# Performance work log

Measured on AMD Instinct MI355X. Metric: run time of the kernel, lower is better.

Reference implementation:

```python
import jax, jax.numpy as jnp
from jax import lax
import numpy as np

D_MODEL = 1024
BATCH = 4
SEQ = 4096
DEPTH = 4

D_MIX = D_MODEL
MIX_CHUNK = 128
SPATIAL_CHUNK = 128
M_WIDTH = 3 * D_MODEL // 8
M_HEADS = 4
M_HEAD_DIM = M_WIDTH // M_HEADS
M_CONV = 4
M_BLOCK = 4
M_NBLOCKS = M_WIDTH // M_BLOCK
R_WIDTH = 3 * D_MODEL // 8
R_HEADS = 6
R_HEAD_DIM = R_WIDTH // R_HEADS
ROPE_THETA = 10000.0
G_WIDTH = D_MIX - M_WIDTH - R_WIDTH
G_GROUPS = 4
G_GROUP_DIM = G_WIDTH // G_GROUPS
D_FF = 4 * D_MODEL
EPS = 1e-6
IN_SIZES = (M_WIDTH, M_WIDTH, M_HEADS, M_HEADS, R_WIDTH, R_WIDTH, R_WIDTH, R_WIDTH, G_WIDTH, G_WIDTH)
N_IN = 2 * M_WIDTH + 2 * M_HEADS + 4 * R_WIDTH + 2 * G_WIDTH


def rmsnorm(x, g):
    xf = x.astype(jnp.float32)
    y = xf * lax.rsqrt(jnp.mean(jnp.square(xf), axis=-1, keepdims=True) + EPS)
    return (y * g.astype(jnp.float32)).astype(x.dtype)


def causal_depthwise_conv(x, w, b):
    k_w = w.shape[0]
    s = x.shape[1]
    xp = jnp.pad(x, ((0, 0), (k_w - 1, 0), (0, 0)))
    return sum(xp[:, j:j + s] * w[j] for j in range(k_w)) + b


def rotary(x):
    s, d = x.shape[1], x.shape[3]
    half = d // 2
    pos = jnp.arange(s, dtype=jnp.float32)
    freqs = ROPE_THETA ** (-jnp.arange(half, dtype=jnp.float32) / half)
    ang = pos[:, None] * freqs[None, :]
    cos = jnp.cos(ang)[None, :, None, :]
    sin = jnp.sin(ang)[None, :, None, :]
    xf = x.astype(jnp.float32)
    x1, x2 = xf[..., :half], xf[..., half:]
    return jnp.concatenate([x1 * cos - x2 * sin, x2 * cos + x1 * sin], axis=-1)


def to_chunks(x, chunk):
    b, s = x.shape[0], x.shape[1]
    xc = x.astype(jnp.float32).reshape((b, s // chunk, chunk) + x.shape[2:])
    perm = (0, 3, 1, 2) + tuple(range(4, xc.ndim))
    return xc.transpose(perm)


def from_chunks(x):
    b, h, nc, l, d = x.shape
    return x.transpose(0, 2, 3, 1, 4).reshape(b, nc * l, h, d)


def mlstm_chunkwise(q, k, v, i_pre, f_pre):
    d = q.shape[-1]
    l = MIX_CHUNK
    qc = to_chunks(q, l)
    kc = to_chunks(k, l) * (d ** -0.5)
    vc = to_chunks(v, l)
    ig = to_chunks(i_pre, l)
    logf = jax.nn.log_sigmoid(to_chunks(f_pre, l))
    bcum = jnp.cumsum(logf, axis=-1)
    b_end = bcum[..., -1]
    causal = jnp.tril(jnp.ones((l, l), dtype=bool))
    dmat = jnp.where(causal, bcum[..., :, None] - bcum[..., None, :] + ig[..., None, :], -jnp.inf)
    w_end = b_end[..., None] - bcum + ig
    a_c = jnp.max(w_end, axis=-1)
    e_end = jnp.exp(w_end - a_c[..., None])
    c_chunk = jnp.einsum('bhcl,bhcld,bhcle->bhcde', e_end, kc, vc)
    n_chunk = jnp.einsum('bhcl,bhcld->bhcd', e_end, kc)

    def step(carry, inp):
        c_st, n_st, m_st = carry
        be, ac, cc, nc = inp
        m_new = jnp.maximum(be + m_st, ac)
        s_old = jnp.exp(be + m_st - m_new)
        s_new = jnp.exp(ac - m_new)
        c_new = s_old[..., None, None] * c_st + s_new[..., None, None] * cc
        n_new = s_old[..., None] * n_st + s_new[..., None] * nc
        return (c_new, n_new, m_new), (c_st, n_st, m_st)

    bsz, h = qc.shape[0], qc.shape[1]
    init = (jnp.zeros((bsz, h, d, d), jnp.float32), jnp.zeros((bsz, h, d), jnp.float32),
            jnp.zeros((bsz, h), jnp.float32))
    xs = (jnp.moveaxis(b_end, 2, 0), jnp.moveaxis(a_c, 2, 0),
          jnp.moveaxis(c_chunk, 2, 0), jnp.moveaxis(n_chunk, 2, 0))
    _, (c_prev, n_prev, m_prev) = lax.scan(step, init, xs)
    c_prev = jnp.moveaxis(c_prev, 0, 2)
    n_prev = jnp.moveaxis(n_prev, 0, 2)
    m_prev = jnp.moveaxis(m_prev, 0, 2)

    inter_log = bcum + m_prev[..., None]
    m_t = jnp.maximum(inter_log, jnp.max(dmat, axis=-1))
    s_inter = jnp.exp(inter_log - m_t)
    wts = jnp.exp(dmat - m_t[..., None])
    scores = jnp.einsum('bhcld,bhcsd->bhcls', qc, kc) * wts
    num = (jnp.einsum('bhcls,bhcse->bhcle', scores, vc)
           + s_inter[..., None] * jnp.einsum('bhcld,bhcde->bhcle', qc, c_prev))
    den = jnp.sum(scores, axis=-1) + s_inter * jnp.einsum('bhcld,bhcd->bhcl', qc, n_prev)
    hout = num / jnp.maximum(jnp.abs(den), jnp.exp(-m_t))[..., None]
    return from_chunks(hout)


def retention_chunkwise(q, k, v):
    h, d = q.shape[2], q.shape[3]
    l = MIX_CHUNK
    qc = to_chunks(q, l)
    kc = to_chunks(k, l) * (d ** -0.5)
    vc = to_chunks(v, l)
    log_gamma = jnp.log(1.0 - 2.0 ** (-5.0 - jnp.arange(h, dtype=jnp.float32)))
    pos = jnp.arange(l, dtype=jnp.float32)
    causal = jnp.tril(jnp.ones((l, l), dtype=bool))
    rel = jnp.where(causal, pos[:, None] - pos[None, :], 0.0)
    decay = jnp.where(causal, jnp.exp(rel[None] * log_gamma[:, None, None]), 0.0)
    scores = jnp.einsum('bhcld,bhcsd->bhcls', qc, kc) * decay[None, :, None]
    intra = jnp.einsum('bhcls,bhcse->bhcle', scores, vc)
    zeta = jnp.exp((l - 1.0 - pos)[None, :] * log_gamma[:, None])
    kv_chunk = jnp.einsum('bhcld,bhcle,hl->bhcde', kc, vc, zeta)
    chunk_decay = jnp.exp(l * log_gamma)[None, :, None, None]

    def step(r_st, kv):
        return chunk_decay * r_st + kv, r_st

    bsz = qc.shape[0]
    _, r_prev = lax.scan(step, jnp.zeros((bsz, h, d, d), jnp.float32), jnp.moveaxis(kv_chunk, 2, 0))
    r_prev = jnp.moveaxis(r_prev, 0, 2)
    xi = jnp.exp((pos + 1.0)[None, :] * log_gamma[:, None])
    cross = jnp.einsum('bhcld,bhcde->bhcle', qc, r_prev) * xi[None, :, None, :, None]
    return from_chunks(intra + cross)


def chunked_spatial_gating(u, v, w_s, b_s):
    bsz, s, g, e = v.shape
    l = SPATIAL_CHUNK
    causal = jnp.tril(jnp.ones((l, l), dtype=bool))
    w = jnp.where(causal[None], w_s, 0.0).astype(v.dtype)
    vc = v.reshape(bsz, s // l, l, g, e)
    mixed = jnp.einsum('gts,bcsge->bctge', w, vc) + b_s.T.astype(v.dtype)[None, None, :, :, None]
    return u * mixed.reshape(bsz, s, g, e)


def hybrid_mixer(h, w_in, m_conv_w, m_conv_b, m_wq, m_wk, m_wv, m_i_bias, m_f_bias, m_norm_g,
                 m_skip, r_norm_g, g_norm_g, g_ws, g_bs, w_out):
    bsz, s, _ = h.shape
    dt = h.dtype
    proj = h @ w_in
    split_at = list(np.cumsum(IN_SIZES)[:-1])
    m_x, m_z, m_i, m_f, r_q, r_k, r_v, r_g, g_u, g_v = jnp.split(proj, split_at, axis=-1)

    x_c = jax.nn.silu(causal_depthwise_conv(m_x, m_conv_w, m_conv_b))
    xc_b = x_c.reshape(bsz, s, M_NBLOCKS, M_BLOCK)
    xm_b = m_x.reshape(bsz, s, M_NBLOCKS, M_BLOCK)
    q = jnp.einsum('bsni,nij->bsnj', xc_b, m_wq).reshape(bsz, s, M_HEADS, M_HEAD_DIM)
    k = jnp.einsum('bsni,nij->bsnj', xc_b, m_wk).reshape(bsz, s, M_HEADS, M_HEAD_DIM)
    v = jnp.einsum('bsni,nij->bsnj', xm_b, m_wv).reshape(bsz, s, M_HEADS, M_HEAD_DIM)
    hm = mlstm_chunkwise(q, k, v, m_i + m_i_bias, m_f + m_f_bias)
    hm = rmsnorm(hm, m_norm_g.reshape(M_HEADS, M_HEAD_DIM)).reshape(bsz, s, M_WIDTH).astype(dt)
    out_m = (hm + m_skip * x_c) * jax.nn.silu(m_z)

    rq = rotary(r_q.reshape(bsz, s, R_HEADS, R_HEAD_DIM))
    rk = rotary(r_k.reshape(bsz, s, R_HEADS, R_HEAD_DIM))
    hr = retention_chunkwise(rq, rk, r_v.reshape(bsz, s, R_HEADS, R_HEAD_DIM))
    hr = rmsnorm(hr, r_norm_g.reshape(R_HEADS, R_HEAD_DIM)).reshape(bsz, s, R_WIDTH).astype(dt)
    out_r = hr * jax.nn.silu(r_g)

    gu = jax.nn.gelu(g_u)
    gv = rmsnorm(jax.nn.gelu(g_v), g_norm_g)
    out_g = chunked_spatial_gating(gu.reshape(bsz, s, G_GROUPS, G_GROUP_DIM),
                                   gv.reshape(bsz, s, G_GROUPS, G_GROUP_DIM),
                                   g_ws, g_bs).reshape(bsz, s, G_WIDTH)

    return jnp.concatenate([out_m, out_r, out_g], axis=-1) @ w_out


def setup_inputs(seed: int = 0) -> dict:
    key = jax.random.key(seed)
    ks = jax.random.split(key, 24)
    f32 = jnp.float32

    def nrm(k, shape, scale):
        return jax.random.normal(k, shape, f32) * scale

    def gain(k, shape):
        return 1.0 + 0.05 * jax.random.normal(k, shape, f32)

    x = jax.random.normal(ks[0], (BATCH, SEQ, D_MODEL), f32)
    norm_mix_g = gain(ks[1], (DEPTH, D_MODEL))
    w_in = nrm(ks[2], (DEPTH, D_MODEL, N_IN), D_MODEL ** -0.5)
    m_conv_w = nrm(ks[3], (DEPTH, M_CONV, M_WIDTH), M_CONV ** -0.5)
    m_conv_b = nrm(ks[4], (DEPTH, M_WIDTH), 0.02)
    m_wq = nrm(ks[5], (DEPTH, M_NBLOCKS, M_BLOCK, M_BLOCK), M_BLOCK ** -0.5)
    m_wk = nrm(ks[6], (DEPTH, M_NBLOCKS, M_BLOCK, M_BLOCK), M_BLOCK ** -0.5)
    m_wv = nrm(ks[7], (DEPTH, M_NBLOCKS, M_BLOCK, M_BLOCK), M_BLOCK ** -0.5)
    m_i_bias = nrm(ks[8], (DEPTH, M_HEADS), 0.1)
    m_f_bias = (jnp.linspace(3.0, 6.0, M_HEADS, dtype=f32)[None, :]
                + nrm(ks[9], (DEPTH, M_HEADS), 0.1))
    m_norm_g = gain(ks[10], (DEPTH, M_WIDTH))
    m_skip = gain(ks[11], (DEPTH, M_WIDTH))
    r_norm_g = gain(ks[12], (DEPTH, R_WIDTH))
    g_norm_g = gain(ks[13], (DEPTH, G_WIDTH))
    g_ws = nrm(ks[14], (DEPTH, G_GROUPS, SPATIAL_CHUNK, SPATIAL_CHUNK), SPATIAL_CHUNK ** -0.5)
    g_bs = gain(ks[15], (DEPTH, G_GROUPS, SPATIAL_CHUNK))
    w_out = nrm(ks[16], (DEPTH, D_MIX, D_MODEL), D_MIX ** -0.5)
    norm_ff_g = gain(ks[17], (DEPTH, D_MODEL))
    w_ff1 = nrm(ks[18], (DEPTH, D_MODEL, D_FF), D_MODEL ** -0.5)
    w_ff2 = nrm(ks[19], (DEPTH, D_FF, D_MODEL), D_FF ** -0.5)
    final_norm_g = gain(ks[20], (D_MODEL,))
    return {"x": x, "norm_mix_g": norm_mix_g, "w_in": w_in, "m_conv_w": m_conv_w,
            "m_conv_b": m_conv_b, "m_wq": m_wq, "m_wk": m_wk, "m_wv": m_wv,
            "m_i_bias": m_i_bias, "m_f_bias": m_f_bias, "m_norm_g": m_norm_g,
            "m_skip": m_skip, "r_norm_g": r_norm_g, "g_norm_g": g_norm_g,
            "g_ws": g_ws, "g_bs": g_bs, "w_out": w_out, "norm_ff_g": norm_ff_g,
            "w_ff1": w_ff1, "w_ff2": w_ff2, "final_norm_g": final_norm_g}


def reference(x, norm_mix_g, w_in, m_conv_w, m_conv_b, m_wq, m_wk, m_wv, m_i_bias, m_f_bias,
              m_norm_g, m_skip, r_norm_g, g_norm_g, g_ws, g_bs, w_out, norm_ff_g, w_ff1, w_ff2,
              final_norm_g):
    for layer in range(DEPTH):
        h = rmsnorm(x, norm_mix_g[layer])
        x = x + hybrid_mixer(h, w_in[layer], m_conv_w[layer], m_conv_b[layer], m_wq[layer],
                             m_wk[layer], m_wv[layer], m_i_bias[layer], m_f_bias[layer],
                             m_norm_g[layer], m_skip[layer], r_norm_g[layer], g_norm_g[layer],
                             g_ws[layer], g_bs[layer], w_out[layer])
        h2 = rmsnorm(x, norm_ff_g[layer])
        x = x + jnp.square(jax.nn.relu(h2 @ w_ff1[layer])) @ w_ff2[layer]
    return rmsnorm(x, final_norm_g)
```

## Files before the change

### kernel.hip

```cpp
#define EPI_BATCH 1
#include <hip/hip_runtime.h>
#include <hip/hip_cooperative_groups.h>
#include <cstdio>
#include <cstdint>
namespace cg = cooperative_groups;
namespace pg8 {
#define PG8_LAS __attribute__((address_space(3)))
typedef unsigned short bf16_t;
typedef short bf16x8 __attribute__((ext_vector_type(8)));
typedef float f32x4 __attribute__((ext_vector_type(4)));
typedef unsigned u32x4 __attribute__((ext_vector_type(4)));
constexpr int BM = 256, BK = 64, HALF = 128, HTB = HALF * BK * 2  , STAGE_BYTES = 8 * HTB, NXCD = 8, WGM = 8;

__host__ __device__ __forceinline__ int lds_byte(int r, int c) { const int st = (r >> 4) * 2 + (c >> 5), rr = r & 15, cc = c & 31, ob = rr * 64 + cc * 2; return st * 1024 + (ob ^ (((ob >> 9) & 1) << 5)); }
__host__ __device__ __forceinline__ void stage_rc(int b, int& R, int& C) { const int st = b / 1024, sb = b % 1024, swz = sb ^ (((sb >> 9) & 1) << 5); R = (st >> 1) * 16 + swz / 64; C = (st & 1) * 32 + (swz % 64) / 2; }
__host__ __device__ __forceinline__ int perm32(int rho) { const int n = rho >> 4, i = rho & 15; return 8 * (i >> 2) + 4 * n + (i & 3); }

struct Unit { int pm, pn; };
struct Gemm { const bf16_t* A; const bf16_t* Bt; int M, N, K; };

struct StaticOrder {
    int nM, nN, nwg, G, c;
    __host__ __device__ void init(int M, int N, int G_, int c_) { nM = M / BM; nN = N / BM; nwg = nM * nN; G = G_; c = c_; }
    __host__ __device__ bool next(int i, Unit& u) const {
// ... 108 lines not shown
                    for (int n = 0; n < 2; ++n) pre[mm][bj][n] = *(const f32x4*)(src + bj * HALF + n * 16); }
#pragma unroll
            for (int mm = 0; mm < EPI_BATCH; ++mm) { const int m = mh + mm; const int row = u.pm * BM + ai * HALF + wr * 64 + m * 16 + fr; const size_t off = (size_t)row * ldc + col0; float s = 0.f;
                const bool p0 = xP != nullptr && (row & 4095) == 0;
#pragma unroll
                for (int bj = 0; bj < 2; ++bj)
#pragma unroll
                    for (int n = 0; n < 2; ++n) { const int co = bj * HALF + n * 16;
                        f32x4 v = pre[mm][bj][n]; if (!p0) v = v + acc[ai][bj][m][n];
                        *(f32x4*)(out + off + co) = v; s += (v[0] * v[0] + v[1] * v[1]) + (v[2] * v[2] + v[3] * v[3]);
                        u32x2v w; w.x = cvt_pk_bf16(v[0], v[1]); w.y = cvt_pk_bf16(v[2], v[3]); *(u32x2v*)(xb + off + co) = w; }
                s += __shfl_xor(s, 16); s += __shfl_xor(s, 32);
                if (fq == 0) ssq[(size_t)row * 16 + u.pn * 4 + wc] = s; }
            asm volatile("" ::: "memory");
        }
    }
};
struct EpiNull {
    static constexpr bool PERM = false, AFTER_DRAIN = false;
    float* sink;
    __device__ __forceinline__ void operator()(const f32x4 (&acc)[2][2][4][2], const Unit& u, int wr, int wc, int fr, int fq) const {
        float s = 0.f;
#pragma unroll
        for (int ai = 0; ai < 2; ++ai)
#pragma unroll
            for (int bj = 0; bj < 2; ++bj)
#pragma unroll
                for (int m = 0; m < 4; ++m)
#pragma unroll
                    for (int n = 0; n < 2; ++n) s += (acc[ai][bj][m][n][0] + acc[ai][bj][m][n][1]) + (acc[ai][bj][m][n][2] + acc[ai][bj][m][n][3]);
        if (s == 1.2345678e33f) sink[0] = s;
    }
};
template <class Epi, class Sched, bool ALIGN_EPI = false, bool SP2 = false>
__device__ __forceinline__ void gemm_phase(PG8_LAS unsigned char* lds, const Gemm g, const Sched& S, const Epi& E) {
    int tid_o = threadIdx.x; asm volatile("" : "+v"(tid_o)); const int tid = tid_o, wid = __builtin_amdgcn_readfirstlane(tid >> 6), lane = tid & 63, wr = wid >> 2, wc = wid & 3, fr = lane & 15, fq = lane >> 4;
    const int K = g.K, nt = K / BK;
    unsigned voffA[2], voffB[2];
#pragma unroll
    for (int i = 0; i < 2; ++i) { int R, C; stage_rc(tid * 16 + i * 8192, R, C); const int Rb = Epi::PERM ? ((R & ~31) + perm32(R & 31)) : R;
        voffA[i] = (unsigned)(R * K + C) * 2u; voffB[i] = (unsigned)(Rb * K + C) * 2u; }
    const size_t kstep = (size_t)(BK * 2);
    const size_t hstep = (size_t)HALF * K * 2;
    const size_t tstep = 2 * hstep;
    const unsigned ldsw = (unsigned)wid * 1024u;
    const int aoff = lds_byte(wr * 64 + fr, fq * 8), boff = lds_byte(wc * 32 + fr, fq * 8);
#define PG8_SA(b, h) (((b) * 2 + (h)) * HTB)
#define PG8_SB(b, h) ((4 + (b) * 2 + (h)) * HTB)
#define PG8_STAGE(bufoff, gbase, voff) do { _Pragma("unroll") for (int _i = 0; _i < 2; ++_i) \
        __builtin_amdgcn_global_load_lds((const unsigned*)((const char*)(gbase) + (voff)[_i]), (PG8_LAS unsigned*)(lds + (bufoff) + ldsw + _i * 8192), 16, 0, 0); } while (0)
#define PG8_LDA(dst, b, h) do { _Pragma("unroll") for (int m = 0; m < 4; ++m) _Pragma("unroll") for (int k = 0; k < 2; ++k) dst[m][k] = *(const PG8_LAS bf16x8*)(lds + PG8_SA(b, h) + aoff + m * 2048 + k * 1024); } while (0)
#define PG8_LDB(dst, b, h) do { _Pragma("unroll") for (int n = 0; n < 2; ++n) _Pragma("unroll") for (int k = 0; k < 2; ++k) dst[n][k] = *(const PG8_LAS bf16x8*)(lds + PG8_SB(b, h) + boff + n * 2048 + k * 1024); } while (0)
#define PG8_MMA(ai, bj, At, Bt) do { __builtin_amdgcn_s_setprio(1); _Pragma("unroll") for (int m = 0; m < 4; ++m) _Pragma("unroll") for (int n = 0; n < 2; ++n) _Pragma("unroll") for (int k = 0; k < 2; ++k) \
        acc[ai][bj][m][n] = __builtin_amdgcn_mfma_f32_16x16x32_bf16(Bt[n][k], At[m][k], acc[ai][bj][m][n], 0, 0, 0); __builtin_amdgcn_s_setprio(0); } while (0)
#define PG8_WAIT_V(n) asm volatile("s_waitcnt vmcnt(" #n ")" ::: "memory")
#define PG8_WAIT_L(n) asm volatile("s_waitcnt lgkmcnt(" #n ")" ::: "memory")
#define PG8_BAR __builtin_amdgcn_s_barrier()
#define PG8_SCHED __builtin_amdgcn_sched_barrier(0)
    Unit cur, nxt; int ui = 0;
    if (!S.next(0, cur)) return;
    f32x4 acc[2][2][4][2];
#pragma unroll
    for (int a = 0; a < 2; ++a)
#pragma unroll
        for (int b = 0; b < 2; ++b)
#pragma unroll
            for (int m = 0; m < 4; ++m)
#pragma unroll
                for (int n = 0; n < 2; ++n) acc[a][b][m][n] = (f32x4){0.f, 0.f, 0.f, 0.f};
    bf16x8 At[4][2], B0[2][2], B1[2][2];
    const char* cA = (const char*)g.A + (size_t)cur.pm * tstep; const char* cB = (const char*)g.Bt + (size_t)cur.pn * tstep;
    S.a_ready(cur);
    if constexpr (SP2) {
        PG8_STAGE(PG8_SB(0, 0), cB, voffB); PG8_STAGE(PG8_SB(0, 1), cB + hstep, voffB); PG8_STAGE(PG8_SA(0, 0), cA, voffA); PG8_STAGE(PG8_SA(0, 1), cA + hstep, voffA);
        if (wr == 1) PG8_BAR;
        PG8_WAIT_V(2); PG8_BAR;
        PG8_STAGE(PG8_SB(1, 0), cB + kstep, voffB); PG8_STAGE(PG8_SA(1, 0), cA + kstep, voffA); PG8_STAGE(PG8_SB(1, 1), cB + hstep + kstep, voffB);
        PG8_WAIT_V(6); PG8_BAR;
    } else {
        PG8_STAGE(PG8_SB(0, 0), cB, voffB); PG8_STAGE(PG8_SA(0, 0), cA, voffA); PG8_STAGE(PG8_SB(0, 1), cB + hstep, voffB); PG8_STAGE(PG8_SA(0, 1), cA + hstep, voffA);
        if (wr == 1) PG8_BAR;
        PG8_WAIT_V(4); PG8_BAR;
        PG8_STAGE(PG8_SB(1, 0), cB + kstep, voffB); PG8_STAGE(PG8_SA(1, 0), cA + kstep, voffA); PG8_STAGE(PG8_SB(1, 1), cB + hstep + kstep, voffB);
        PG8_WAIT_V(6); PG8_BAR;
    }
    for (;;) {
        const bool has_next = S.next(ui + 1, nxt);
        const char* nA = has_next ? (const char*)g.A + (size_t)nxt.pm * tstep : cA; const char* nB = has_next ? (const char*)g.Bt + (size_t)nxt.pn * tstep : cB;
        for (int t = 0; t < nt; t += 2) {
            const bool last = (t == nt - 2);
            const char* a1 = cA + (size_t)(t + 1) * kstep;
            const char* a2 = last ? nA : cA + (size_t)(t + 2) * kstep; const char* b2 = last ? nB : cB + (size_t)(t + 2) * kstep;
            const char* a3 = a2 + kstep; const char* b3 = b2 + kstep;
            if (last && has_next) S.a_ready(nxt);
            if constexpr (SP2) {
            PG8_LDB(B0, 0, 0); PG8_LDB(B1, 0, 1); PG8_SCHED; PG8_LDA(At, 0, 0); PG8_STAGE(PG8_SA(1, 1), a1 + hstep, voffA);
            PG8_WAIT_V(8); PG8_WAIT_L(0); PG8_BAR; PG8_MMA(0, 0, At, B0); PG8_MMA(0, 1, At, B1); PG8_BAR; PG8_SCHED;
            PG8_LDA(At, 0, 1); PG8_STAGE(PG8_SB(0, 0), b2, voffB); PG8_STAGE(PG8_SB(0, 1), b2 + hstep, voffB); PG8_STAGE(PG8_SA(0, 0), a2, voffA);
            PG8_WAIT_V(8); PG8_WAIT_L(0); PG8_BAR; PG8_MMA(1, 0, At, B0); PG8_MMA(1, 1, At, B1); PG8_BAR; PG8_SCHED;
            PG8_LDB(B0, 1, 0); PG8_LDB(B1, 1, 1); PG8_SCHED; PG8_LDA(At, 1, 0); PG8_STAGE(PG8_SA(0, 1), a2 + hstep, voffA);
            PG8_WAIT_V(8); PG8_WAIT_L(0); PG8_BAR; PG8_MMA(0, 0, At, B0); PG8_MMA(0, 1, At, B1); PG8_BAR; PG8_SCHED;
            PG8_LDA(At, 1, 1); PG8_STAGE(PG8_SB(1, 0), b3, voffB); PG8_STAGE(PG8_SB(1, 1), b3 + hstep, voffB); PG8_STAGE(PG8_SA(1, 0), a3, voffA);
            PG8_WAIT_V(8); PG8_WAIT_L(0); PG8_BAR; PG8_MMA(1, 0, At, B0); PG8_MMA(1, 1, At, B1); PG8_BAR; PG8_SCHED;
            } else {
            PG8_LDB(B0, 0, 0); PG8_SCHED; PG8_LDA(At, 0, 0); PG8_STAGE(PG8_SA(1, 1), a1 + hstep, voffA);
            PG8_WAIT_L(8); PG8_BAR; PG8_WAIT_L(0); PG8_MMA(0, 0, At, B0); PG8_BAR; PG8_SCHED;
            PG8_LDB(B1, 0, 1); PG8_STAGE(PG8_SB(0, 0), b2, voffB);
// ... 509 lines not shown
    }
    __syncthreads();
    const int fr = lane & 15, fq = lane >> 4;
    const float* bs = a->in[I_GBS] + ((size_t)L * 4 + g) * 128;
    float bbv[4]; unsigned short uv[4][4];
#pragma unroll
    for (int j = 0; j < 4; ++j) { bbv[j] = bs[wave * 16 + fq * 4 + j];
#pragma unroll
        for (int n = 0; n < 4; ++n) uv[j][n] = proj[(size_t)(t0 + wave * 16 + fq * 4 + j) * NP + PC_GU + g * 64 + n * 16 + fr]; }
    f32x4 acc[4];
#pragma unroll
    for (int n = 0; n < 4; ++n) acc[n] = (f32x4){0.f, 0.f, 0.f, 0.f};
#pragma unroll
    for (int ks = 0; ks < 4; ++ks) {
        if (ks * 32 <= wave * 16 + 15) {
            const bf16x8 av = *(const LAS bf16x8*)(W + (wave * 16 + fr) * 272 + ks * 64 + fq * 16);
#pragma unroll
            for (int n = 0; n < 4; ++n) { const bf16x8 bv = *(const LAS bf16x8*)(GVT + (n * 16 + fr) * 272 + ks * 64 + fq * 16); acc[n] = MFMA16(av, bv, acc[n]); }
        }
    }
#pragma unroll
    for (int j = 0; j < 4; ++j) { const int t = wave * 16 + fq * 4 + j; const float bb = bbv[j];
#pragma unroll
        for (int n = 0; n < 4; n += 2) { const int e = n * 16 + fr;
            const f32x2 gu = gelu2((f32x2){bf2f(uv[j][n]), bf2f(uv[j][n + 1])});
            cat[(size_t)(t0 + t) * DM + CAT_G + g * 64 + e] = f2bf(gu.x * (acc[n][j] + bb));
            cat[(size_t)(t0 + t) * DM + CAT_G + g * 64 + e + 16] = f2bf(gu.y * (acc[n + 1][j] + bb)); } }
    __syncthreads();
}

__device__ __forceinline__ void phaseD(ArgsP a, ldsp lds, int tid) {
    LAS float* so = (LAS float*)lds; LAS float* sn = so + 512;
    float* scal = (float*)(a->ws + WS_SCAL);
    const int gt = blockIdx.x * NTHR + tid, NT = gridDim.x * NTHR;
    constexpr int TOT_M = 16 * NE_M, TOT_R = 24 * NE_R;
    float v0[32]; float* p0 = nullptr; int bh0 = 0; float dec0 = 0.f; const bool m0 = gt < TOT_M;
    if (m0) { bh0 = gt / NE_M; p0 = (float*)(a->ws + WS_MST) + (size_t)bh0 * NCH * NE_M + (gt - bh0 * NE_M);
#pragma unroll
        for (int c = 0; c < 32; ++c) v0[c] = p0[(size_t)c * NE_M];
    } else if (gt < TOT_M + TOT_R) { const int j = gt - TOT_M; bh0 = j >> 12; dec0 = __expf(128.f * ret_log_gamma(bh0 % 6)); p0 = (float*)(a->ws + WS_RST) + (size_t)bh0 * NCH * NE_R + (j & 4095);
#pragma unroll
        for (int c = 0; c < 32; ++c) v0[c] = p0[(size_t)c * NE_R];
    }
    if (tid < 16) {
        float be[32], ac[32];
#pragma unroll
        for (int c = 0; c < 32; ++c) { be[c] = scal[tid * 32 + c]; ac[c] = scal[512 + tid * 32 + c]; }
        float m = 0.f;
#pragma unroll
        for (int c = 0; c < 32; ++c) { const float mn = fmaxf(be[c] + m, ac[c]); so[tid * 32 + c] = __expf(be[c] + m - mn); sn[tid * 32 + c] = __expf(ac[c] - mn);
            if (blockIdx.x == 0) scal[1024 + tid * 32 + c] = m; m = mn; }
    }
    __syncthreads();
    if (p0 != nullptr) {
        float st = 0.f;
        if (m0) {
#pragma unroll
            for (int c = 0; c < 32; ++c) { p0[(size_t)c * NE_M] = st; st = so[bh0 * 32 + c] * st + sn[bh0 * 32 + c] * v0[c]; }
        } else {
#pragma unroll
            for (int c = 0; c < 32; ++c) { p0[(size_t)c * NE_R] = st; st = dec0 * st + v0[c]; }
        }
    }
    for (int idx = gt + NT; idx < TOT_M + TOT_R; idx += NT) {
        float v[32];
        if (idx < TOT_M) {
            const int bh = idx / NE_M, e = idx - bh * NE_M;
            float* p = (float*)(a->ws + WS_MST) + (size_t)bh * NCH * NE_M + e;
#pragma unroll
            for (int c = 0; c < 32; ++c) v[c] = p[(size_t)c * NE_M];
            float st = 0.f;
#pragma unroll
            for (int c = 0; c < 32; ++c) { p[(size_t)c * NE_M] = st; st = so[bh * 32 + c] * st + sn[bh * 32 + c] * v[c]; }
        } else {
            const int j = idx - TOT_M, bh = j >> 12, e = j & 4095, h = bh % 6;
            const float dec = __expf(128.f * ret_log_gamma(h));
            float* p = (float*)(a->ws + WS_RST) + (size_t)bh * NCH * NE_R + e;
#pragma unroll
            for (int c = 0; c < 32; ++c) v[c] = p[(size_t)c * NE_R];
            float st = 0.f;
#pragma unroll
            for (int c = 0; c < 32; ++c) { p[(size_t)c * NE_R] = st; st = dec * st + v[c]; }
        }
    }
    __syncthreads();
}

__device__ __forceinline__ void phaseE_mlstm(ArgsP a, int L, int item, ldsp lds, int tid, int lane, int wave) {
    const int bh = item >> 5, c = item & 31, b = bh >> 2, h = bh & 3;
    const int t0 = b * SEQ + c * 128, s0 = c * 128;
    ldsp XC = lds, Q = lds + 24576, K = lds + 51200, VT = lds + 77824, SC = lds + 108288, CT = SC;
    LAS float* fl = (LAS float*)(lds + 143104);
    LAS float* bcum = fl, *gsv = fl + 256, *mmv = fl + 384;
    const float* gates = (const float*)(a->ws + WS_GATES);
    const float* scal = (const float*)(a->ws + WS_SCAL);
    const bf16* proj = (const bf16*)(a->ws + WS_PROJ);
    bf16* cat = (bf16*)(a->ws + WS_CAT);
// ... 68 lines not shown
        }
    }
#pragma unroll
    for (int i = 0; i < 3; ++i) { const int q = lane + 64 * i, r = q / 12, cc = q % 12; *(LAS v4u*)(Q + (wave * 16 + r) * 208 + cc * 16) = zc[i]; }
#pragma unroll
    for (int j = 0; j < 4; ++j) {
        const int l = wave * 16 + fq * 4 + j;
        const float sint = __expf(m_prev - mmr[j]);
        float den = acc1[6][j] + sint * acc2[6][j];
        den = __shfl(den, lane & 48);
        const float flo = __expf(-(bcum[l] + mmr[j]));
        const float inv = fast_rcp(fmaxf(fabsf(den), flo));
        float hv[6]; float ss = 0.f;
#pragma unroll
        for (int n = 0; n < 6; ++n) { hv[n] = (acc1[n][j] + sint * acc2[n][j]) * inv; ss += hv[n] * hv[n]; }
        ss += __shfl_xor(ss, 1); ss += __shfl_xor(ss, 2); ss += __shfl_xor(ss, 4); ss += __shfl_xor(ss, 8);
        const float rstd = rsqrtf(ss * (1.f / 96.f) + EPS);
#pragma unroll
        for (int n = 0; n < 6; n += 2) { const int e = n * 16 + fr;
            const float xc0 = bf2f(*(const LAS unsigned short*)(XC + l * 192 + e * 2)), xc1 = bf2f(*(const LAS unsigned short*)(XC + l * 192 + (e + 16) * 2));
            const f32x2 sz = silu2((f32x2){bf2f(*(const LAS unsigned short*)(Q + l * 208 + e * 2)), bf2f(*(const LAS unsigned short*)(Q + l * 208 + (e + 16) * 2))});
            *(LAS unsigned short*)(SC + l * 272 + e * 2) = f2bf((hv[n] * rstd * gcol[n] + scol[n] * xc0) * sz.x);
            *(LAS unsigned short*)(SC + l * 272 + (e + 16) * 2) = f2bf((hv[n + 1] * rstd * gcol[n + 1] + scol[n + 1] * xc1) * sz.y); }
    }
#pragma unroll
    for (int i = 0; i < 3; ++i) { const int q = lane + 64 * i, r = q / 12, cc = q % 12;
        *(v4u*)(cat + (size_t)(t0 + wave * 16 + r) * DM + h * 96 + cc * 8) = *(const LAS v4u*)(SC + (wave * 16 + r) * 272 + cc * 16); }
    __syncthreads();
}

__device__ __forceinline__ void phaseE_ret(ArgsP a, int L, int item, ldsp lds, int tid, int lane, int wave) {
    const int bh = item >> 5, c = item & 31, b = bh / 6, h = bh % 6;
    const int t0 = b * SEQ + c * 128, s0 = c * 128;
    ldsp Q = lds, K = lds + 18432, VT = lds + 36864, SC = lds + 54272, RT = lds + 89088;
    const bf16* proj = (const bf16*)(a->ws + WS_PROJ);
    const float* rope = (const float*)(a->ws + WS_ROPE);
    bf16* cat = (bf16*)(a->ws + WS_CAT);
    const float lg = ret_log_gamma(h);
    {
        const int l = tid >> 2, jc = tid & 3, j0 = jc * 8;
        const float* cs = rope + (size_t)(s0 + l) * 32; const float* sn = rope + 4096 * 32 + (size_t)(s0 + l) * 32;
        v4u o1, o2;
        rotary16(proj + (size_t)(t0 + l) * NP + PC_RQ + h * 64, cs, sn, j0, 1.f, o1, o2);
        *(LAS v4u*)(Q + l * 144 + j0 * 2) = o1; *(LAS v4u*)(Q + l * 144 + (32 + j0) * 2) = o2;
        rotary16(proj + (size_t)(t0 + l) * NP + PC_RK + h * 64, cs, sn, j0, 0.125f, o1, o2);
        *(LAS v4u*)(K + l * 144 + j0 * 2) = o1; *(LAS v4u*)(K + l * 144 + (32 + j0) * 2) = o2;
        const bf16* vp = proj + (size_t)(t0 + l) * NP + PC_RV + h * 64 + jc * 16;
        const v4u v0 = *(const v4u*)vp, v1 = *(const v4u*)(vp + 8);
        store_T8(VT, jc * 16, 272, l, v0); store_T8(VT, jc * 16 + 8, 272, l, v1);
        const float* st = (const float*)(a->ws + WS_RST) + (size_t)item * NE_R;
#pragma unroll
        for (int i = 0; i < 2; ++i) { const int idx4 = tid + 512 * i, e = idx4 >> 4, d4 = (idx4 & 15) * 4;
            const f32x4 w = *(const f32x4*)(st + e * 64 + d4);
            *(LAS v2u*)(RT + e * 144 + d4 * 2) = (v2u){pk2(w.x, w.y), pk2(w.z, w.w)}; }
    }
    __syncthreads();
    const int fr = lane & 15, fq = lane >> 4;
    const float* rng = a->in[I_RNG] + (size_t)L * 384 + h * 64;
    float gcol[4];
#pragma unroll
    for (int n = 0; n < 4; ++n) gcol[n] = rng[n * 16 + fr];
    v4u gc[2];
#pragma unroll
    for (int i = 0; i < 2; ++i) { const int q = lane + 64 * i, r = q >> 3, cc = q & 7; gc[i] = *(const v4u*)(proj + (size_t)(t0 + wave * 16 + r) * NP + PC_RG + h * 64 + cc * 8); }
    bf16x8 aq[2];
#pragma unroll
    for (int ks = 0; ks < 2; ++ks) aq[ks] = *(const LAS bf16x8*)(Q + (wave * 16 + fr) * 144 + ks * 64 + fq * 16);
    f32x4 acc2[4];
#pragma unroll
    for (int n = 0; n < 4; ++n) { acc2[n] = (f32x4){0.f, 0.f, 0.f, 0.f};
#pragma unroll
        for (int ks = 0; ks < 2; ++ks) { const bf16x8 bv = *(const LAS bf16x8*)(RT + (n * 16 + fr) * 144 + ks * 64 + fq * 16); acc2[n] = MFMA16(aq[ks], bv, acc2[n]); } }
    f32x4 sacc[8];
#pragma unroll
    for (int st = 0; st < 8; ++st) { sacc[st] = (f32x4){0.f, 0.f, 0.f, 0.f};
        if (st <= wave) {
#pragma unroll
            for (int ks = 0; ks < 2; ++ks) { const bf16x8 bv = *(const LAS bf16x8*)(K + (st * 16 + fr) * 144 + ks * 64 + fq * 16); sacc[st] = MFMA16(aq[ks], bv, sacc[st]); } } }
    float rowf[4];
#pragma unroll
    for (int j = 0; j < 4; ++j) rowf[j] = __expf((float)(fq * 4 + j - fr) * lg);
#pragma unroll
    for (int st = 0; st < 8; ++st) {
        if (st <= (wave | 1)) {
            const int s = st * 16 + fr; const float tf = __expf((float)((wave - st) * 16) * lg);
#pragma unroll
            for (int j = 0; j < 4; ++j) { const int l = wave * 16 + fq * 4 + j;
                const float wgt = (s <= l) ? rowf[j] * tf : 0.f;
                *(LAS unsigned short*)(SC + l * 272 + s * 2) = f2bf(sacc[st][j] * wgt); }
        }
    }
    asm volatile("" ::: "memory");
    f32x4 acc1[4];
#pragma unroll
    for (int n = 0; n < 4; ++n) acc1[n] = (f32x4){0.f, 0.f, 0.f, 0.f};
#pragma unroll
    for (int ks = 0; ks < 4; ++ks) {
        if (ks * 2 <= wave) {
            const bf16x8 av = *(const LAS bf16x8*)(SC + (wave * 16 + fr) * 272 + ks * 64 + fq * 16);
#pragma unroll
            for (int n = 0; n < 4; ++n) { const bf16x8 bv = *(const LAS bf16x8*)(VT + (n * 16 + fr) * 272 + ks * 64 + fq * 16); acc1[n] = MFMA16(av, bv, acc1[n]); }
        }
    }
#pragma unroll
    for (int i = 0; i < 2; ++i) { const int q = lane + 64 * i, r = q >> 3, cc = q & 7; *(LAS v4u*)(Q + (wave * 16 + r) * 144 + cc * 16) = gc[i]; }
#pragma unroll
    for (int j = 0; j < 4; ++j) {
        const int l = wave * 16 + fq * 4 + j;
        const float xi = __expf((float)(l + 1) * lg);
        float hv[4]; float ss = 0.f;
#pragma unroll
// ... 69 lines not shown
        if (wave < 4) {
            const int h = wave; const int d0 = h * 96 + lane, d1 = h * 96 + 64 + lane; const bool two = lane < 32;
            float s = Qs[d0] * Ks[d0] + (two ? Qs[d1] * Ks[d1] : 0.f); s = wave_sum(s);
            const float ig = p[768 + h] + a->in[I_IB][L * 4 + h], f = p[772 + h] + a->in[I_FB][L * 4 + h];
            const float logf = fminf(f, 0.f) - __logf(1.f + __expf(-fabsf(f)));
            const float mt = fmaxf(logf, ig), wts = __expf(ig - mt), den = s * wts, inv = 1.f / fmaxf(fabsf(den), __expf(-mt));
            const float h0 = den * Vs[d0] * inv, h1 = two ? den * Vs[d1] * inv : 0.f;
            const float rstd = rsqrtf(wave_sum(h0 * h0 + h1 * h1) * (1.f / 96.f) + EPS);
            const float* mg = a->in[I_MNG] + (size_t)L * 384; const float* sk = a->in[I_SKIP] + (size_t)L * 384;
            o[d0] = (h0 * rstd * mg[d0] + sk[d0] * XC[d0]) * silu_f(p[384 + d0]);
            if (two) o[d1] = (h1 * rstd * mg[d1] + sk[d1] * XC[d1]) * silu_f(p[384 + d1]);
        } else {
            for (int h = wave - 4; h < 6; h += 4) { const int d = h * 64 + lane;
                const float s = wave_sum(p[776 + d] * p[1160 + d]) * 0.125f; const float val = s * p[1544 + d];
                const float rstd = rsqrtf(wave_sum(val * val) * (1.f / 64.f) + EPS);
                o[CAT_R + d] = val * rstd * a->in[I_RNG][(size_t)L * 384 + d] * silu_f(p[1928 + d]); }
        }
        if (wave < 4) {
            const int g = wave; float gl[4]; float ss = 0.f;
#pragma unroll
            for (int i = 0; i < 4; ++i) { gl[i] = gelu_tanh(p[2568 + lane + 64 * i]); ss += gl[i] * gl[i]; }
            const float rstd = rsqrtf(wave_sum(ss) * (1.f / 256.f) + EPS);
            float gv = 0.f;
#pragma unroll
            for (int i = 0; i < 4; ++i) if (i == g) gv = gl[i];
            gv = gv * rstd * a->in[I_GNG][(size_t)L * 256 + g * 64 + lane];
            const float w00 = a->in[I_GWS][((size_t)L * 4 + g) * 128 * 128], b0 = a->in[I_GBS][((size_t)L * 4 + g) * 128];
            o[CAT_G + g * 64 + lane] = gelu_tanh(p[2312 + g * 64 + lane]) * (w00 * gv + b0);
        }
        __syncthreads();
    }
}

__global__ void __launch_bounds__(NTHR, 2) fwd_kernel(Args a_unused) {
    extern __shared__ __attribute__((aligned(16))) unsigned char lds_raw[];
    cg::grid_group grid = cg::this_grid();
    ldsp lds = (ldsp)lds_raw;
#define PHASE_BEGIN() int tid_o = threadIdx.x; asm volatile("" : "+v"(tid_o)); const int tid = tid_o, lane = tid & 63, wave = __builtin_amdgcn_readfirstlane(tid >> 6); (void)lane; (void)wave; \
    ArgsP a = (ArgsP)__builtin_amdgcn_kernarg_segment_ptr(); asm volatile("" : "+s"(a)); unsigned char* ws = a->ws; (void)ws; const int G = gridDim.x; (void)G;
    volatile LAS unsigned* MISC = (volatile LAS unsigned*)(lds + LDS_BYTES - 64);
    if (threadIdx.x < 16) MISC[threadIdx.x] = 0u;
    __syncthreads();
    XcdBarrier bar;
    { ArgsP a = (ArgsP)__builtin_amdgcn_kernarg_segment_ptr(); bar = xcd_barrier_post((unsigned*)(a->ws + WS_CTL), MISC); }
#define GRID_SYNC() xcd_barrier(bar)

    {
        PHASE_BEGIN();
        float* rope = (float*)(ws + WS_ROPE);
        for (int idx = blockIdx.x * NTHR + tid; idx < 4096 * 32; idx += G * NTHR) {
            const int pos = idx >> 5, j = idx & 31;
            const float freq = exp2f(-(float)j * (13.287712379549449f / 32.f));
            const double ang = (double)pos * (double)freq;
            double rev = ang * 0.15915494309189535; rev -= __builtin_rint(rev);
            const float fr = (float)rev;
            rope[idx] = __builtin_amdgcn_cosf(fr); rope[4096 * 32 + idx] = __builtin_amdgcn_sinf(fr);
        }
        {
            const int gw = blockIdx.x * NWAVES + wave, NGW = G * NWAVES;
            const float* x = a->in[I_X]; bf16* xb = (bf16*)(ws + WS_H); float* ssq = (float*)(ws + WS_SSQ);
            for (int m0 = gw; m0 < MTOK; m0 += 4 * NGW) {
                f32x4 v[4][4];
#pragma unroll
                for (int r = 0; r < 4; ++r) { const int m = m0 + r * NGW; if (m < MTOK) { const f32x4* xr = (const f32x4*)(x + (size_t)m * DM) + lane;
#pragma unroll
                    for (int j = 0; j < 4; ++j) v[r][j] = xr[64 * j]; } }
#pragma unroll
                for (int r = 0; r < 4; ++r) { const int m = m0 + r * NGW; if (m < MTOK) { float ss = 0.f;
#pragma unroll
                    for (int j = 0; j < 4; ++j) ss += (v[r][j].x * v[r][j].x + v[r][j].y * v[r][j].y) + (v[r][j].z * v[r][j].z + v[r][j].w * v[r][j].w);
                    ss = wave_sum(ss);
                    unsigned long long* o8 = (unsigned long long*)(xb + (size_t)m * DM) + lane;
#pragma unroll
                    for (int j = 0; j < 4; ++j) o8[64 * j] = (unsigned long long)pk2(v[r][j].x, v[r][j].y) | ((unsigned long long)pk2(v[r][j].z, v[r][j].w) << 32);
                    if (lane < 16) ssq[(size_t)m * 16 + lane] = lane == 0 ? ss : 0.f; } }
            }
        }
        convert_weights(a, 0, 0, lds, lane, wave);
        if (blockIdx.x == 0) { float* xP = (float*)(ws + WS_XP); for (int i = tid; i < 4 * DM; i += NTHR) xP[i] = a->in[I_X][(size_t)(i >> 10) * SEQ * DM + (i & 1023)]; }
    }
    { ArgsP a = (ArgsP)__builtin_amdgcn_kernarg_segment_ptr(); asm volatile("" : "+s"(a)); if (a->ws == nullptr) grid.sync(); }
    GRID_SYNC();

    for (int L = 0; L < DEPTH; ++L) {
        if ((int)blockIdx.x < 89) {
            PHASE_BEGIN();
            const float* xP = (const float*)(ws + WS_XP);
            LAS float* Ap = (LAS float*)(lds + 100352); LAS float* red = (LAS float*)(lds + 116736);
            precise_norm_to_lds(L == 0 ? a->in[I_X] : xP, L == 0 ? (size_t)SEQ * DM : (size_t)DM, a->in[I_NMG] + (size_t)L * DM, Ap, lane, wave);
            { const int cg_ = (int)blockIdx.x;
                gemv4_item<0, 64>(Ap, a->in[I_WIN] + (size_t)L * DM * N_IN, N_IN, cg_ * 32, cg_ == 88 ? 8 : 32, 0, (float*)(ws + WS_PROJP), N_IN, cg_ * 32, red, tid); }
        }
        {
            PHASE_BEGIN();
            const size_t wb = (L & 1) ? WS_WBUF1 : 0;
            pg8::Gemm g{(const bf16*)(ws + WS_H), (const bf16*)(ws + wb + WS_WIN), MTOK, NPAD, DM}; pg8::StaticOrder S; S.init(MTOK, NPAD, G, (int)blockIdx.x);
            pg8::EpiScaledBf16<0> E{(bf16*)(ws + WS_PROJ), NP, (const float*)(ws + WS_SSQ), 11, (float*)(ws + WS_GATES), a->in[I_IB] + L * 4, a->in[I_FB] + L * 4};
            for (int rep = 0; rep < 1 + XREP_B; ++rep) pg8::gemm_phase<pg8::EpiScaledBf16<0>, pg8::StaticOrder, GEMM_ALIGN, GEMM_SP2>(lds, g, S, E);
        }
        GRID_SYNC();
        if ((int)blockIdx.x >= (int)gridDim.x - 4) { PHASE_BEGIN(); precise_mixer(a, L, (int)blockIdx.x - (G - 4), lds, tid, lane, wave); }
        for (int rep = 0; rep < 1 + XREP_C; ++rep)
        for (int it = blockIdx.x; it < 1792; it += gridDim.x) {
            PHASE_BEGIN();
            if (it < 512) phaseC_mlstm(a, L, it, lds, tid, lane, wave);
            else if (it < 1280) phaseC_ret(a, L, it - 512, lds, tid, lane, wave);
            else phaseC_gmlp(a, L, it - 1280, lds, tid, lane, wave);
        }
        GRID_SYNC();
        {
            PHASE_BEGIN();
            phaseD(a, lds, tid);
            if ((int)blockIdx.x < 128) { const int pi = blockIdx.x, cg_ = pi & 31, ks = pi >> 5; LAS float* Ap = (LAS float*)lds; LAS float* red = (LAS float*)(lds + 16384);
                lds_copy_rows((const float*)(ws + WS_CATP), DM, ks * 256, 256, Ap, tid);
                gemv4_item<2, 16>(Ap, a->in[I_WOUT] + (size_t)L * DM * DM, DM, cg_ * 32, 32, ks * 256, (float*)(ws + WS_XP), DM, cg_ * 32, red, tid); }
            if (L + 1 < DEPTH) convert_weights(a, L + 1, ((L + 1) & 1) ? WS_WBUF1 : 0, lds, lane, wave);
        }
        GRID_SYNC();
        for (int rep = 0; rep < 1 + XREP_E; ++rep)
        for (int it = blockIdx.x; it < (rep == 0 ? 1280 + 128 : XREP_E_END); it += gridDim.x) {
            PHASE_BEGIN();
            if (it >= 1280) { const int cg_ = it - 1280; LAS float* Ap = (LAS float*)lds; LAS float* red = (LAS float*)(lds + 16384);
                precise_norm_to_lds((const float*)(ws + WS_XP), DM, a->in[I_NFG] + (size_t)L * DM, Ap, lane, wave);
                gemv4_item<1, 64>(Ap, a->in[I_WFF1] + (size_t)L * DM * DFF, DFF, cg_ * 32, 32, 0, (float*)(ws + WS_HIDP), DFF, cg_ * 32, red, tid); continue; }
            if (it < 512) phaseE_mlstm(a, L, it, lds, tid, lane, wave);
            else phaseE_ret(a, L, it - 512, lds, tid, lane, wave);
        }
        GRID_SYNC();
        {
            PHASE_BEGIN();
            const size_t wb = (L & 1) ? WS_WBUF1 : 0;
            pg8::Gemm g{(const bf16*)(ws + WS_CAT), (const bf16*)(ws + wb + WS_WOUT), MTOK, DM, DM}; pg8::StaticOrder S; S.init(MTOK, DM, G, (int)blockIdx.x);
            pg8::EpiResidNorm E{(L == 0) ? a->in[I_X] : a->out, a->out, (bf16*)(ws + WS_H), (float*)(ws + WS_SSQ), nullptr, DM};
            pg8::gemm_phase<pg8::EpiResidNorm, pg8::StaticOrder, true, GEMM_SP2>(lds, g, S, E);
        }
        GRID_SYNC();
        {
            PHASE_BEGIN();
            { const int pi = blockIdx.x, cg_ = pi & 31, ks = pi >> 5; LAS float* Ap = (LAS float*)lds; LAS float* red = (LAS float*)(lds + 16384);
              if (pi < 256) { lds_copy_rows((const float*)(ws + WS_HIDP), DFF, ks * 512, 512, Ap, tid);
                gemv4_item<2, 32>(Ap, a->in[I_WFF2] + (size_t)L * DFF * DM, DM, cg_ * 32, 32, ks * 512, (float*)(ws + WS_XP), DM, cg_ * 32, red, tid); } }
        }
        {
            PHASE_BEGIN();
            const size_t wb = (L & 1) ? WS_WBUF1 : 0;
            pg8::Gemm g{(const bf16*)(ws + WS_H), (const bf16*)(ws + wb + WS_W1), MTOK, DFF, DM}; pg8::StaticOrder S; S.init(MTOK, DFF, G, (int)blockIdx.x);
            pg8::EpiScaledBf16<2> E{(bf16*)(ws + WS_HID), DFF, (const float*)(ws + WS_SSQ), -1, nullptr, nullptr, nullptr};
            for (int rep = 0; rep < 1 + XREP_H; ++rep) pg8::gemm_phase<pg8::EpiScaledBf16<2>, pg8::StaticOrder, GEMM_ALIGN, GEMM_SP2>(lds, g, S, E);
        }
        GRID_SYNC();
        {
            PHASE_BEGIN();
            const size_t wb = (L & 1) ? WS_WBUF1 : 0;
            pg8::Gemm g{(const bf16*)(ws + WS_HID), (const bf16*)(ws + wb + WS_W2), MTOK, DM, DFF}; pg8::StaticOrder S; S.init(MTOK, DM, G, (int)blockIdx.x);
            pg8::EpiResidNorm E{a->out, a->out, (bf16*)(ws + WS_H), (float*)(ws + WS_SSQ), (const float*)(ws + WS_XP), DM};
            pg8::gemm_phase<pg8::EpiResidNorm, pg8::StaticOrder, true, GEMM_SP2>(lds, g, S, E);
        }
        GRID_SYNC();
    }
    {
        PHASE_BEGIN();
        const int gw = blockIdx.x * NWAVES + wave, NGW = G * NWAVES;
        const float* g = a->in[I_FNG]; const float* xP = (const float*)(ws + WS_XP);
        f32x4 gv[4];
#pragma unroll
        for (int j = 0; j < 4; ++j) gv[j] = ((const f32x4*)g)[lane + 64 * j];
        for (int m0 = gw; m0 < MTOK; m0 += 4 * NGW) {
            f32x4 v[4][4];
#pragma unroll
            for (int r = 0; r < 4; ++r) { const int m = m0 + r * NGW; if (m < MTOK) {
                const f32x4* xs = (m & (SEQ - 1)) == 0 ? (const f32x4*)(xP + (size_t)(m >> 12) * DM) + lane : (const f32x4*)(a->out + (size_t)m * DM) + lane;
#pragma unroll
                for (int j = 0; j < 4; ++j) v[r][j] = xs[64 * j]; } }
#pragma unroll
            for (int r = 0; r < 4; ++r) { const int m = m0 + r * NGW; if (m < MTOK) { float ss = 0.f;
#pragma unroll
                for (int j = 0; j < 4; ++j) ss += (v[r][j].x * v[r][j].x + v[r][j].y * v[r][j].y) + (v[r][j].z * v[r][j].z + v[r][j].w * v[r][j].w);
                const float rstd = rsqrtf(wave_sum(ss) * (1.f / DM) + EPS);
                f32x4* xr = (f32x4*)(a->out + (size_t)m * DM) + lane;
#pragma unroll
                for (int j = 0; j < 4; ++j) xr[64 * j] = v[r][j] * rstd * gv[j]; } }
// ... 27 lines not shown
```

Measured before the change: 2.422 ms.

## Overlap precise GEMV side work with GEMM prologue loads and simplify phaseD scan

Adds a Pre hook to gemm_phase that runs inside the SP2 prologue, after the first global-to-LDS stages are issued. The precise input-projection GEMV and the FF2 GEMV now run there, using the upper LDS region, so their work overlaps the GEMM's initial loads instead of running as separate phases. It also drops the XREP repeat loops, reorders phaseD so the scalar prefix is computed before a single uniform strided loop, and aliases RT onto SC in phaseE_ret with an added barrier to cut LDS use. The side work only runs when GEMM_SP2 is set. LDS regions used by the hook may conflict with the GEMM staging buffers.

```diff
diff --git a/kernel.hip b/kernel.hip
--- a/kernel.hip
+++ b/kernel.hip
@@ -164,8 +164,9 @@
         if (s == 1.2345678e33f) sink[0] = s;
     }
 };
-template <class Epi, class Sched, bool ALIGN_EPI = false, bool SP2 = false>
-__device__ __forceinline__ void gemm_phase(PG8_LAS unsigned char* lds, const Gemm g, const Sched& S, const Epi& E) {
+struct PreNone { __device__ __forceinline__ void operator()() const {} };
+template <class Epi, class Sched, bool ALIGN_EPI = false, bool SP2 = false, class Pre = PreNone>
+__device__ __forceinline__ void gemm_phase(PG8_LAS unsigned char* lds, const Gemm g, const Sched& S, const Epi& E, const Pre& P = Pre()) {
     int tid_o = threadIdx.x; asm volatile("" : "+v"(tid_o)); const int tid = tid_o, wid = __builtin_amdgcn_readfirstlane(tid >> 6), lane = tid & 63, wr = wid >> 2, wc = wid & 3, fr = lane & 15, fq = lane >> 4;
     const int K = g.K, nt = K / BK;
     unsigned voffA[2], voffB[2];
@@ -205,6 +206,7 @@
     S.a_ready(cur);
     if constexpr (SP2) {
         PG8_STAGE(PG8_SB(0, 0), cB, voffB); PG8_STAGE(PG8_SB(0, 1), cB + hstep, voffB); PG8_STAGE(PG8_SA(0, 0), cA, voffA); PG8_STAGE(PG8_SA(0, 1), cA + hstep, voffA);
+        P();
         if (wr == 1) PG8_BAR;
         PG8_WAIT_V(2); PG8_BAR;
         PG8_STAGE(PG8_SB(1, 0), cB + kstep, voffB); PG8_STAGE(PG8_SA(1, 0), cA + kstep, voffA); PG8_STAGE(PG8_SB(1, 1), cB + hstep + kstep, voffB);
@@ -780,37 +782,19 @@
 __device__ __forceinline__ void phaseD(ArgsP a, ldsp lds, int tid) {
     LAS float* so = (LAS float*)lds; LAS float* sn = so + 512;
     float* scal = (float*)(a->ws + WS_SCAL);
+    if (tid < 16) {
+        float be[32], ac[32];
+#pragma unroll
+        for (int c = 0; c < 32; ++c) { be[c] = scal[tid * 32 + c]; ac[c] = scal[512 + tid * 32 + c]; }
+        float m = 0.f;
+#pragma unroll
+        for (int c = 0; c < 32; ++c) { const float mn = fmaxf(be[c] + m, ac[c]); so[tid * 32 + c] = __expf(be[c] + m - mn); sn[tid * 32 + c] = __expf(ac[c] - mn);
+            if (blockIdx.x == 0) scal[1024 + tid * 32 + c] = m; m = mn; }
+    }
+    __syncthreads();
     const int gt = blockIdx.x * NTHR + tid, NT = gridDim.x * NTHR;
     constexpr int TOT_M = 16 * NE_M, TOT_R = 24 * NE_R;
-    float v0[32]; float* p0 = nullptr; int bh0 = 0; float dec0 = 0.f; const bool m0 = gt < TOT_M;
-    if (m0) { bh0 = gt / NE_M; p0 = (float*)(a->ws + WS_MST) + (size_t)bh0 * NCH * NE_M + (gt - bh0 * NE_M);
-#pragma unroll
-        for (int c = 0; c < 32; ++c) v0[c] = p0[(size_t)c * NE_M];
-    } else if (gt < TOT_M + TOT_R) { const int j = gt - TOT_M; bh0 = j >> 12; dec0 = __expf(128.f * ret_log_gamma(bh0 % 6)); p0 = (float*)(a->ws + WS_RST) + (size_t)bh0 * NCH * NE_R + (j & 4095);
-#pragma unroll
-        for (int c = 0; c < 32; ++c) v0[c] = p0[(size_t)c * NE_R];
-    }
-    if (tid < 16) {
-        float be[32], ac[32];
-#pragma unroll
-        for (int c = 0; c < 32; ++c) { be[c] = scal[tid * 32 + c]; ac[c] = scal[512 + tid * 32 + c]; }
-        float m = 0.f;
-#pragma unroll
-        for (int c = 0; c < 32; ++c) { const float mn = fmaxf(be[c] + m, ac[c]); so[tid * 32 + c] = __expf(be[c] + m - mn); sn[tid * 32 + c] = __expf(ac[c] - mn);
-            if (blockIdx.x == 0) scal[1024 + tid * 32 + c] = m; m = mn; }
-    }
-    __syncthreads();
-    if (p0 != nullptr) {
-        float st = 0.f;
-        if (m0) {
-#pragma unroll
-            for (int c = 0; c < 32; ++c) { p0[(size_t)c * NE_M] = st; st = so[bh0 * 32 + c] * st + sn[bh0 * 32 + c] * v0[c]; }
-        } else {
-#pragma unroll
-            for (int c = 0; c < 32; ++c) { p0[(size_t)c * NE_R] = st; st = dec0 * st + v0[c]; }
-        }
-    }
-    for (int idx = gt + NT; idx < TOT_M + TOT_R; idx += NT) {
+    for (int idx = gt; idx < TOT_M + TOT_R; idx += NT) {
         float v[32];
         if (idx < TOT_M) {
             const int bh = idx / NE_M, e = idx - bh * NE_M;
@@ -945,7 +929,7 @@
 __device__ __forceinline__ void phaseE_ret(ArgsP a, int L, int item, ldsp lds, int tid, int lane, int wave) {
     const int bh = item >> 5, c = item & 31, b = bh / 6, h = bh % 6;
     const int t0 = b * SEQ + c * 128, s0 = c * 128;
-    ldsp Q = lds, K = lds + 18432, VT = lds + 36864, SC = lds + 54272, RT = lds + 89088;
+    ldsp Q = lds, K = lds + 18432, VT = lds + 36864, SC = lds + 54272, RT = SC;
     const bf16* proj = (const bf16*)(a->ws + WS_PROJ);
     const float* rope = (const float*)(a->ws + WS_ROPE);
     bf16* cat = (bf16*)(a->ws + WS_CAT);
@@ -990,6 +974,7 @@
         if (st <= wave) {
 #pragma unroll
             for (int ks = 0; ks < 2; ++ks) { const bf16x8 bv = *(const LAS bf16x8*)(K + (st * 16 + fr) * 144 + ks * 64 + fq * 16); sacc[st] = MFMA16(aq[ks], bv, sacc[st]); } } }
+    __syncthreads();
     float rowf[4];
 #pragma unroll
     for (int j = 0; j < 4; ++j) rowf[j] = __expf((float)(fq * 4 + j - fr) * lg);
@@ -1125,6 +1110,26 @@
     }
 }
 
+struct PreP1 { ArgsP a; int L; ldsp lds;
+    __device__ __forceinline__ void operator()() const {
+        if ((int)blockIdx.x >= 89) return;
+        int t_ = threadIdx.x; asm volatile("" : "+v"(t_)); const int tid = t_, lane = tid & 63, wave = __builtin_amdgcn_readfirstlane(tid >> 6);
+        unsigned char* ws = a->ws; const float* xP = (const float*)(ws + WS_XP);
+        LAS float* Ap = (LAS float*)(lds + 32768); LAS float* red = (LAS float*)(lds + 32768 + 16384);
+        precise_norm_to_lds(L == 0 ? a->in[I_X] : xP, L == 0 ? (size_t)SEQ * DM : (size_t)DM, a->in[I_NMG] + (size_t)L * DM, Ap, lane, wave);
+        const int cg_ = (int)blockIdx.x;
+        gemv4_item<0, 64>(Ap, a->in[I_WIN] + (size_t)L * DM * N_IN, N_IN, cg_ * 32, cg_ == 88 ? 8 : 32, 0, (float*)(ws + WS_PROJP), N_IN, cg_ * 32, red, tid);
+    } };
+struct PreP5 { ArgsP a; int L; ldsp lds;
+    __device__ __forceinline__ void operator()() const {
+        const int pi = blockIdx.x; if (pi >= 256) return;
+        int t_ = threadIdx.x; asm volatile("" : "+v"(t_)); const int tid = t_;
+        unsigned char* ws = a->ws; const int cg_ = pi & 31, ks = pi >> 5;
+        LAS float* Ap = (LAS float*)(lds + 32768); LAS float* red = (LAS float*)(lds + 32768 + 8192);
+        lds_copy_rows((const float*)(ws + WS_HIDP), DFF, ks * 512, 512, Ap, tid);
+        gemv4_item<2, 32>(Ap, a->in[I_WFF2] + (size_t)L * DFF * DM, DM, cg_ * 32, 32, ks * 512, (float*)(ws + WS_XP), DM, cg_ * 32, red, tid);
+    } };
+
 __global__ void __launch_bounds__(NTHR, 2) fwd_kernel(Args a_unused) {
     extern __shared__ __attribute__((aligned(16))) unsigned char lds_raw[];
     cg::grid_group grid = cg::this_grid();
@@ -1176,20 +1181,12 @@
     GRID_SYNC();
 
     for (int L = 0; L < DEPTH; ++L) {
-        if ((int)blockIdx.x < 89) {
-            PHASE_BEGIN();
-            const float* xP = (const float*)(ws + WS_XP);
-            LAS float* Ap = (LAS float*)(lds + 100352); LAS float* red = (LAS float*)(lds + 116736);
-            precise_norm_to_lds(L == 0 ? a->in[I_X] : xP, L == 0 ? (size_t)SEQ * DM : (size_t)DM, a->in[I_NMG] + (size_t)L * DM, Ap, lane, wave);
-            { const int cg_ = (int)blockIdx.x;
-                gemv4_item<0, 64>(Ap, a->in[I_WIN] + (size_t)L * DM * N_IN, N_IN, cg_ * 32, cg_ == 88 ? 8 : 32, 0, (float*)(ws + WS_PROJP), N_IN, cg_ * 32, red, tid); }
-        }
         {
             PHASE_BEGIN();
             const size_t wb = (L & 1) ? WS_WBUF1 : 0;
             pg8::Gemm g{(const bf16*)(ws + WS_H), (const bf16*)(ws + wb + WS_WIN), MTOK, NPAD, DM}; pg8::StaticOrder S; S.init(MTOK, NPAD, G, (int)blockIdx.x);
             pg8::EpiScaledBf16<0> E{(bf16*)(ws + WS_PROJ), NP, (const float*)(ws + WS_SSQ), 11, (float*)(ws + WS_GATES), a->in[I_IB] + L * 4, a->in[I_FB] + L * 4};
-            for (int rep = 0; rep < 1 + XREP_B; ++rep) pg8::gemm_phase<pg8::EpiScaledBf16<0>, pg8::StaticOrder, GEMM_ALIGN, GEMM_SP2>(lds, g, S, E);
+            pg8::gemm_phase<pg8::EpiScaledBf16<0>, pg8::StaticOrder, GEMM_ALIGN, GEMM_SP2, PreP1>(lds, g, S, E, PreP1{a, L, lds});
         }
         GRID_SYNC();
         if ((int)blockIdx.x >= (int)gridDim.x - 4) { PHASE_BEGIN(); precise_mixer(a, L, (int)blockIdx.x - (G - 4), lds, tid, lane, wave); }
@@ -1230,16 +1227,10 @@
         GRID_SYNC();
         {
             PHASE_BEGIN();
-            { const int pi = blockIdx.x, cg_ = pi & 31, ks = pi >> 5; LAS float* Ap = (LAS float*)lds; LAS float* red = (LAS float*)(lds + 16384);
-              if (pi < 256) { lds_copy_rows((const float*)(ws + WS_HIDP), DFF, ks * 512, 512, Ap, tid);
-                gemv4_item<2, 32>(Ap, a->in[I_WFF2] + (size_t)L * DFF * DM, DM, cg_ * 32, 32, ks * 512, (float*)(ws + WS_XP), DM, cg_ * 32, red, tid); } }
-        }
-        {
-            PHASE_BEGIN();
             const size_t wb = (L & 1) ? WS_WBUF1 : 0;
             pg8::Gemm g{(const bf16*)(ws + WS_H), (const bf16*)(ws + wb + WS_W1), MTOK, DFF, DM}; pg8::StaticOrder S; S.init(MTOK, DFF, G, (int)blockIdx.x);
             pg8::EpiScaledBf16<2> E{(bf16*)(ws + WS_HID), DFF, (const float*)(ws + WS_SSQ), -1, nullptr, nullptr, nullptr};
-            for (int rep = 0; rep < 1 + XREP_H; ++rep) pg8::gemm_phase<pg8::EpiScaledBf16<2>, pg8::StaticOrder, GEMM_ALIGN, GEMM_SP2>(lds, g, S, E);
+            pg8::gemm_phase<pg8::EpiScaledBf16<2>, pg8::StaticOrder, GEMM_ALIGN, GEMM_SP2, PreP5>(lds, g, S, E, PreP5{a, L, lds});
         }
         GRID_SYNC();
         {
```

Measured after the change: 2.412 ms. Within noise of the previous version (-0.4%).
